# Kernel optimization log

Measured on AMD Instinct MI355X. Metric: run time of the kernel, lower is better.

The kernel has to match this reference:

```python
import math
import jax
import jax.numpy as jnp
from jax import lax

D_MODEL = 1024
BATCH = 4
SEQ = 8192
DEPTH = 4
DEC_BATCH = 16
DEC_SEQ = 64
PAST_LEN = 4096

CHUNK = 64
N_MIXERS = 4
Q_BLOCK = 128
NORM_EPS = 1e-6
ROPE_THETA = 10000.0
NEG_INF = -1e30
D_FF = 4 * D_MODEL

S5_GROUP = 16
S5_GROUPS = D_MODEL // S5_GROUP
S5_STATE = 64
S5_SCAN_BLOCK = 128
S5_DT_MIN = 1e-3
S5_DT_MAX = 1e-1

DIFF_HEADS = 8
DIFF_DH = D_MODEL // (2 * DIFF_HEADS)
DIFF_LAYER = 1
LAMBDA_INIT = 0.8 - 0.6 * math.exp(-0.3 * DIFF_LAYER)

MLA_HEADS = 16
MLA_Q_RANK = 256
MLA_KV_RANK = 128
MLA_NOPE = 64
MLA_ROPE = 32
MLA_V = 64
MLA_SCALE = (MLA_NOPE + MLA_ROPE) ** -0.5

SGU_CHUNK = 128
SGU_WIDTH = 2 * D_MODEL
SGU_GROUPS = 8
SGU_GDIM = SGU_WIDTH // SGU_GROUPS


def rmsnorm(x, g):
    xf = x.astype(jnp.float32)
    y = xf * lax.rsqrt(jnp.mean(xf * xf, axis=-1, keepdims=True) + NORM_EPS)
    return (y * g.astype(jnp.float32)).astype(x.dtype)


def modulate(x, g, shift, scale):
    return rmsnorm(x, g) * (1.0 + scale[:, None, :]) + shift[:, None, :]


def rope(x, pos):
    half = x.shape[-1] // 2
    inv_freq = ROPE_THETA ** (-jnp.arange(half, dtype=jnp.float32) / half)
    ang = pos.astype(jnp.float32)[:, None] * inv_freq[None, :]
    cos = jnp.cos(ang)[:, None, :]
    sin = jnp.sin(ang)[:, None, :]
    xf = x.astype(jnp.float32)
    x1, x2 = xf[..., :half], xf[..., half:]
    return jnp.concatenate([x1 * cos - x2 * sin, x1 * sin + x2 * cos], axis=-1).astype(x.dtype)


def block_causal_sweep(fn, q_parts, seq_len):
    nb = seq_len // Q_BLOCK
    key_chunk = jnp.arange(seq_len) // CHUNK

    def to_blocks(a):
        return jnp.moveaxis(a.reshape((a.shape[0], nb, Q_BLOCK) + a.shape[2:]), 1, 0)

    def body(args):
        j, qs = args
        q_chunk = (j * Q_BLOCK + jnp.arange(Q_BLOCK)) // CHUNK
        mask = key_chunk[None, :] <= q_chunk[:, None]
        return fn(qs, mask)

    out = lax.map(body, (jnp.arange(nb), tuple(to_blocks(a) for a in q_parts)))
    out = jnp.moveaxis(out, 0, 1)
    return out.reshape((out.shape[0], seq_len) + out.shape[3:])


def _lin_combine(e1, e2):
    a1, b1 = e1
    a2, b2 = e2
    return a1 * a2, a2 * b1 + b2


def s5_mixer(h, h0_re, h0_im, a_re, a_im, b_re, b_im, c_re, c_im, d, log_dt, w_glu_a, w_glu_b):
    B, L, _ = h.shape
    f32 = jnp.float32
    lam = lax.complex(a_re.astype(f32), a_im.astype(f32))
    dt = jnp.exp(log_dt.astype(f32))[:, None]
    a_bar = jnp.exp(lam * dt)
    b_bar = ((a_bar - 1.0) / lam)[..., None] * lax.complex(b_re.astype(f32), b_im.astype(f32))
    c_mat = lax.complex(c_re.astype(f32), c_im.astype(f32))
    u = h.astype(f32).reshape(B, L, S5_GROUPS, S5_GROUP)
    if h0_re is None:
        h0 = jnp.zeros((B, S5_GROUPS, S5_STATE), jnp.complex64)
    else:
        h0 = lax.complex(h0_re.astype(f32), h0_im.astype(f32))
    T = S5_SCAN_BLOCK if L % S5_SCAN_BLOCK == 0 else L
    ub = jnp.moveaxis(u.reshape(B, L // T, T, S5_GROUPS, S5_GROUP), 1, 0)

    def block(hc, u_blk):
        bu = jnp.einsum('gpc,btgc->btgp', b_bar, u_blk.astype(jnp.complex64))
        bu = bu.at[:, 0].add(a_bar * hc)
        a = jnp.broadcast_to(a_bar, bu.shape)
        _, hs = lax.associative_scan(_lin_combine, (a, bu), axis=1)
        y = jnp.real(jnp.einsum('gcp,btgp->btgc', c_mat, hs))
        return hs[:, -1], y

    h_last, ys = lax.scan(block, h0, ub)
    y = jnp.moveaxis(ys, 0, 1).reshape(B, L, D_MODEL) + d.astype(f32) * h.astype(f32)
    z = jax.nn.gelu(y).astype(h.dtype)
    out = (z @ w_glu_a) * jax.nn.sigmoid(z @ w_glu_b)
    return out, jnp.real(h_last).astype(h.dtype), jnp.imag(h_last).astype(h.dtype)


def diff_core(q, k, v, lam, mask):
    s = jnp.einsum('bqhcd,bkhcd->bhcqk', q, k, preferred_element_type=jnp.float32) * (DIFF_DH ** -0.5)
    if mask is not None:
        s = jnp.where(mask, s, NEG_INF)
    p = jax.nn.softmax(s, axis=-1)
    a = p[:, :, 0] - lam * p[:, :, 1]
    return jnp.einsum('bhqk,bkhe->bqhe', a, v).astype(v.dtype)


def diff_attn_mixer(h, pos, cache_k, cache_v, w_qkv, lq1, lk1, lq2, lk2, g_sub, w_o):
    B, L, _ = h.shape
    q, k, v = jnp.split(h @ w_qkv, 3, axis=-1)
    q = rope(q.reshape(B, L, 2 * DIFF_HEADS, DIFF_DH), pos).reshape(B, L, DIFF_HEADS, 2, DIFF_DH)
    k = rope(k.reshape(B, L, 2 * DIFF_HEADS, DIFF_DH), pos).reshape(B, L, DIFF_HEADS, 2, DIFF_DH)
    v = v.reshape(B, L, DIFF_HEADS, 2 * DIFF_DH)
    f32 = jnp.float32
    lam = (jnp.exp(jnp.sum(lq1.astype(f32) * lk1.astype(f32)))
           - jnp.exp(jnp.sum(lq2.astype(f32) * lk2.astype(f32))) + LAMBDA_INIT)
    if cache_k is None:
        o = block_causal_sweep(lambda qs, m: diff_core(qs[0], k, v, lam, m), (q,), L)
    else:
        P = cache_k.shape[1]
        k_all = jnp.concatenate([cache_k.reshape(B, P, DIFF_HEADS, 2, DIFF_DH), k], axis=1)
        v_all = jnp.concatenate([cache_v, v], axis=1)
        o = diff_core(q, k_all, v_all, lam, None)
    o = rmsnorm(o, g_sub) * (1.0 - LAMBDA_INIT)
    out = o.reshape(B, L, D_MODEL) @ w_o
    return out, k.reshape(B, L, DIFF_HEADS, 2 * DIFF_DH), v


def mla_core(q_nope, q_rope, k_nope, k_rope, v, mask):
    s = (jnp.einsum('bqhn,bkhn->bhqk', q_nope, k_nope, preferred_element_type=jnp.float32)
         + jnp.einsum('bqhe,bke->bhqk', q_rope, k_rope, preferred_element_type=jnp.float32)) * MLA_SCALE
    if mask is not None:
        s = jnp.where(mask, s, NEG_INF)
    p = jax.nn.softmax(s, axis=-1)
    return jnp.einsum('bhqk,bkhv->bqhv', p, v).astype(v.dtype)


def mla_mixer(h, pos, cache_ckv, cache_krope, w_dq, g_q, w_uq, w_dkv, g_kv, w_uk, w_uv, w_o):
    B, L, _ = h.shape
    q = (rmsnorm(h @ w_dq, g_q) @ w_uq).reshape(B, L, MLA_HEADS, MLA_NOPE + MLA_ROPE)
    q_nope = q[..., :MLA_NOPE]
    q_rope = rope(q[..., MLA_NOPE:], pos)
    kv = h @ w_dkv
    ckv = rmsnorm(kv[..., :MLA_KV_RANK], g_kv)
    krope = rope(kv[..., None, MLA_KV_RANK:], pos)[:, :, 0]
    if cache_ckv is None:
        ckv_all, krope_all = ckv, krope
    else:
        ckv_all = jnp.concatenate([cache_ckv, ckv], axis=1)
        krope_all = jnp.concatenate([cache_krope, krope], axis=1)
    k_nope = jnp.einsum('bkr,rhn->bkhn', ckv_all, w_uk)
    v = jnp.einsum('bkr,rhv->bkhv', ckv_all, w_uv)
    if cache_ckv is None:
        o = block_causal_sweep(lambda qs, m: mla_core(qs[0], qs[1], k_nope, krope_all, v, m),
                               (q_nope, q_rope), L)
    else:
        o = mla_core(q_nope, q_rope, k_nope, krope_all, v, None)
    out = o.reshape(B, L, MLA_HEADS * MLA_V) @ w_o
    return out, ckv, krope


def sgu_mixer(h, w_in, g_v, w_s, b_s, w_out):
    B, L, _ = h.shape
    u, v = jnp.split(jax.nn.gelu(h @ w_in), 2, axis=-1)
    v = rmsnorm(v, g_v)
    T = min(L, SGU_CHUNK)
    vb = v.reshape(B, L // T, T, SGU_GROUPS, SGU_GDIM)
    w = jnp.tril(w_s[:, :T, :T])
    sv = jnp.einsum('gts,bnsgd->bntgd', w, vb) + b_s[:, :T].T[:, :, None]
    out = (u * sv.reshape(B, L, SGU_WIDTH)) @ w_out
    return out, v


def sq_relu_mlp(h, w_up, w_down):
    return jnp.square(jax.nn.relu(h @ w_up)) @ w_down


def run_trunk(x, c, pos, past, p):
    new = {}
    cond = jax.nn.silu(c)
    for i in range(DEPTH):
        mod = cond @ p['w_ada'][i] + p['b_ada'][i]
        sh1, sc1, gt1, sh2, sc2, gt2 = jnp.split(mod, 6, axis=-1)
        h = modulate(x, p['g_mix'][i], sh1, sc1)
        kind = i % N_MIXERS
        if kind == 0:
            h0_re = None if past is None else past['s5_re']
            h0_im = None if past is None else past['s5_im']
            out, new['s5_re'], new['s5_im'] = s5_mixer(
                h, h0_re, h0_im, p['s5_a_re'], p['s5_a_im'], p['s5_b_re'], p['s5_b_im'],
                p['s5_c_re'], p['s5_c_im'], p['s5_d'], p['s5_log_dt'], p['s5_w_glu_a'], p['s5_w_glu_b'])
        elif kind == 1:
            ck = None if past is None else past['diff_k']
            cv = None if past is None else past['diff_v']
            out, new['diff_k'], new['diff_v'] = diff_attn_mixer(
                h, pos, ck, cv, p['diff_w_qkv'], p['diff_lambda_q1'], p['diff_lambda_k1'],
                p['diff_lambda_q2'], p['diff_lambda_k2'], p['diff_g_sub'], p['diff_w_o'])
        elif kind == 2:
            cc = None if past is None else past['mla_ckv']
            cr = None if past is None else past['mla_krope']
            out, new['mla_ckv'], new['mla_krope'] = mla_mixer(
                h, pos, cc, cr, p['mla_w_dq'], p['mla_g_q'], p['mla_w_uq'], p['mla_w_dkv'],
                p['mla_g_kv'], p['mla_w_uk'], p['mla_w_uv'], p['mla_w_o'])
        else:
            out, new['sgu_v'] = sgu_mixer(h, p['sgu_w_in'], p['sgu_g_v'], p['sgu_w_s'],
                                          p['sgu_b_s'], p['sgu_w_out'])
        x = x + (1.0 + gt1)[:, None, :] * out
        h = modulate(x, p['g_ffn'][i], sh2, sc2)
        x = x + (1.0 + gt2)[:, None, :] * sq_relu_mlp(h, p['w_up'][i], p['w_down'][i])
    return rmsnorm(x, p['g_final']), new


def setup_inputs(seed: int = 0) -> dict:
    key = jax.random.key(seed)
    keys = list(jax.random.split(key, 64))
    f32 = jnp.float32
    counter = [0]

    def nxt():
        k = keys[counter[0]]
        counter[0] += 1
        return k

    def nrm(shape, scale=1.0):
        return jax.random.normal(nxt(), shape, f32) * scale

# ... rest of the reference not shown
```

## Files before the change

kernel.hip:

```cpp
#include <hip/hip_runtime.h>
#include <hip/hip_cooperative_groups.h>
#include <stdint.h>
#include <stdio.h>
namespace cg = cooperative_groups;

#ifndef MK_SINGLE
#define MK_SINGLE 1
#endif

typedef unsigned short bf16_t;
typedef __attribute__((ext_vector_type(8))) short bf16x8;
typedef __attribute__((ext_vector_type(4))) short s16x4;
typedef __attribute__((ext_vector_type(4))) unsigned u32x4;
typedef __attribute__((ext_vector_type(16))) float f32x16;
typedef __bf16 bf2_t __attribute__((ext_vector_type(2)));
typedef float fl2_t __attribute__((ext_vector_type(2)));
#define DI __device__ __forceinline__
#define MFMA(a, b, c) __builtin_amdgcn_mfma_f32_32x32x16_bf16((a), (b), (c), 0, 0, 0)

constexpr int NTP = 32768, NTS = 1024, NT = 33792;
constexpr int SLK = 4160;
constexpr int KROWS = 99328;
constexpr float NORM_EPS = 1e-6f;
constexpr float LAMBDA_INIT = 0.35550906759096933f;
// ... 93 lines not shown
    ra[i] = *(const uint4*)(af(lr + 32 * i, 0) + lc);
    rb[i] = *(const uint4*)(bf(lr + 32 * i, 0) + lc);
  }
#pragma unroll
  for (int i = 0; i < 4; ++i) {
    *(uint4*)(sA + (lr + 32 * i) * LST + lc) = ra[i];
    *(uint4*)(sB + (lr + 32 * i) * LST + lc) = rb[i];
  }
  __syncthreads();
  for (int kt = 0; kt < nkt; ++kt) {
    const bool more = (kt + 1 < nkt);
    if (more) {
#pragma unroll
      for (int i = 0; i < 4; ++i) {
        ra[i] = *(const uint4*)(af(lr + 32 * i, kt + 1) + lc);
        rb[i] = *(const uint4*)(bf(lr + 32 * i, kt + 1) + lc);
      }
    }
    const bf16_t* pa = sA + (kt & 1) * 128 * LST + (wm * 64 + r) * LST + h * 8;
    const bf16_t* pb = sB + (kt & 1) * 128 * LST + (wn * 64 + r) * LST + h * 8;
#pragma unroll
    for (int ks = 0; ks < 4; ++ks) {
      bf16x8 a0 = *(const bf16x8*)(pa + ks * 16);
      bf16x8 a1 = *(const bf16x8*)(pa + 32 * LST + ks * 16);
      bf16x8 b0 = *(const bf16x8*)(pb + ks * 16);
      bf16x8 b1 = *(const bf16x8*)(pb + 32 * LST + ks * 16);
      acc[0][0] = MFMA(a0, b0, acc[0][0]);
      acc[0][1] = MFMA(a0, b1, acc[0][1]);
      acc[1][0] = MFMA(a1, b0, acc[1][0]);
      acc[1][1] = MFMA(a1, b1, acc[1][1]);
    }
    if (more) {
      const int nb = ((kt + 1) & 1) * 128 * LST;
#pragma unroll
      for (int i = 0; i < 4; ++i) {
        *(uint4*)(sA + nb + (lr + 32 * i) * LST + lc) = ra[i];
        *(uint4*)(sB + nb + (lr + 32 * i) * LST + lc) = rb[i];
      }
    }
    __syncthreads();
  }
#pragma unroll
  for (int mi = 0; mi < 2; ++mi)
#pragma unroll
    for (int g = 0; g < 4; ++g) {
      float4 v0 = {acc[mi][0][4 * g], acc[mi][0][4 * g + 1], acc[mi][0][4 * g + 2], acc[mi][0][4 * g + 3]};
      float4 v1 = {acc[mi][1][4 * g], acc[mi][1][4 * g + 1], acc[mi][1][4 * g + 2], acc[mi][1][4 * g + 3]};
      epi(wm * 64 + mi * 32 + 8 * g + 4 * h, wn * 64 + r, v0, v1);
      __builtin_amdgcn_sched_barrier(0);
    }
}


template <class AF, class BF, class EPI>
DI void gemm_tile256(bf16_t* smem, AF af, BF bf, int nkt, EPI epi) {
  const int tid = threadIdx.x, lane = tid & 63, wave = tid >> 6;
  const int wm = wave >> 1, wn = wave & 1, r = lane & 31, h = lane >> 5;
  bf16_t* sA = smem;
  bf16_t* sB = smem + 256 * LST;
  f32x16 acc[4][2];
#pragma unroll
  for (int a = 0; a < 4; ++a)
#pragma unroll
    for (int b = 0; b < 2; ++b)
#pragma unroll
      for (int i = 0; i < 16; ++i) acc[a][b][i] = 0.f;
  const int lr = tid >> 3, lc = (tid & 7) * 8;
  u32x4 rg[12];
#pragma unroll
  for (int i = 0; i < 8; ++i) rg[i] = *(const u32x4*)(af(lr + 32 * i, 0) + lc);
#pragma unroll
  for (int i = 0; i < 4; ++i) rg[8 + i] = *(const u32x4*)(bf(lr + 32 * i, 0) + lc);
  for (int kt = 0; kt < nkt; ++kt) {
    __syncthreads();
#pragma unroll
    for (int i = 0; i < 8; ++i) *(u32x4*)(sA + (lr + 32 * i) * LST + lc) = rg[i];
#pragma unroll
    for (int i = 0; i < 4; ++i) *(u32x4*)(sB + (lr + 32 * i) * LST + lc) = rg[8 + i];
    __syncthreads();
    if (kt + 1 < nkt) {
#pragma unroll
      for (int i = 0; i < 8; ++i) rg[i] = *(const u32x4*)(af(lr + 32 * i, kt + 1) + lc);
#pragma unroll
      for (int i = 0; i < 4; ++i) rg[8 + i] = *(const u32x4*)(bf(lr + 32 * i, kt + 1) + lc);
    }
    const bf16_t* pa = sA + (wm * 128 + r) * LST + h * 8;
    const bf16_t* pb = sB + (wn * 64 + r) * LST + h * 8;
#pragma unroll
    for (int ks = 0; ks < 4; ++ks) {
      const bf16x8 b0 = *(const bf16x8*)(pb + ks * 16);
      const bf16x8 b1 = *(const bf16x8*)(pb + 32 * LST + ks * 16);
#pragma unroll
      for (int mi = 0; mi < 4; ++mi) {
        const bf16x8 a = *(const bf16x8*)(pa + mi * 32 * LST + ks * 16);
        acc[mi][0] = MFMA(a, b0, acc[mi][0]);
        acc[mi][1] = MFMA(a, b1, acc[mi][1]);
      }
    }
  }
  __syncthreads();
#pragma unroll
  for (int mi = 0; mi < 4; ++mi)
#pragma unroll
    for (int g = 0; g < 4; ++g) {
      float4 v0 = {acc[mi][0][4 * g], acc[mi][0][4 * g + 1], acc[mi][0][4 * g + 2], acc[mi][0][4 * g + 3]};
      float4 v1 = {acc[mi][1][4 * g], acc[mi][1][4 * g + 1], acc[mi][1][4 * g + 2], acc[mi][1][4 * g + 3]};
      epi(wm * 128 + mi * 32 + 8 * g + 4 * h, wn * 64 + r, v0, v1);
      __builtin_amdgcn_sched_barrier(0);
    }
}

template <bool SPLIT, class EPI>
DI void run_gemm256(bf16_t* smem, const bf16_t* A, int lda, const bf16_t* B, int ldb, int mtiles, int ntiles, int nkt, EPI epi) {
  const int T = mtiles * ntiles, G = gridDim.x;
  int full = T, S = 1;
  if (SPLIT) {
    const int R = T % G;
    if (R > 0) {
      full = T - R;
      S = 16;
      while (S > 1 && (S * R > G || S > nkt)) S >>= 1;
    }
  }
  const int items = full + (T - full) * S;
  for (int it = blockIdx.x; it < items; it += G) {
    int t = it, k0 = 0, nk = nkt; bool part = false;
    if (it >= full) { const int j = it - full; t = full + j / S; nk = nkt / S; k0 = (j % S) * nk; part = (S > 1); }
    const int mt = t / ntiles, nt = t % ntiles;
    const bf16_t* a0 = A + (long)mt * 256 * lda + k0 * 64;
    const bf16_t* b0 = B + (long)nt * 128 * ldb + k0 * 64;
    gemm_tile256(smem, [=](int r, int kt) { return a0 + (long)r * lda + kt * 64; }, [=](int r, int kt) { return b0 + (long)r * ldb + kt * 64; }, nk,
                 [=](int row0, int col, float4 v0, float4 v1) { epi(mt * 256 + row0, nt * 128 + col, v0, v1, part); });
  }
}

DI float f4get(const float4& v, int j) { return j == 0 ? v.x : (j == 1 ? v.y : (j == 2 ? v.z : v.w)); }

template <class F>
DI void prep_w(bf16_t* dst, int K, int N, int ld, F colsrc) {
  const long total = (long)N * (K / 8);
  for (long idx = (long)blockIdx.x * 256 + threadIdx.x; idx < total; idx += (long)gridDim.x * 256) {
    const int n = (int)(idx % N);
    const int kg = (int)(idx / N);
    const float* s = colsrc(n);
    uint4 o = {0u, 0u, 0u, 0u};
    if (s) {
      s += (long)kg * 8 * ld;
      float v0 = s[0], v1 = s[(long)ld], v2 = s[2l * ld], v3 = s[3l * ld], v4 = s[4l * ld], v5 = s[5l * ld], v6 = s[6l * ld], v7 = s[7l * ld];
      o.x = pack2(v0, v1); o.y = pack2(v2, v3); o.z = pack2(v4, v5); o.w = pack2(v6, v7);
    }
    *(uint4*)(dst + (long)n * K + kg * 8) = o;
  }
}

DI void phase0(const P& p, float* smf) {
  unsigned char* ws = p.ws;
  const int gt = blockIdx.x * 256 + threadIdx.x, gs = gridDim.x * 256;
  {
    float* modp = (float*)(ws + W_MODP);
    for (int it = blockIdx.x; it < 768; it += gridDim.x) {
      const int kc = it / 96, ch = it % 96;
      __syncthreads();
      for (int e = threadIdx.x; e < 20 * 128; e += 256) {
        const int m = e >> 7, k = e & 127;
        const float c = (m < 4) ? p.in[2][m * 1024 + kc * 128 + k] : p.in[3][(m - 4) * 1024 + kc * 128 + k];
        smf[k * 20 + m] = c / (1.f + __expf(-c));
      }
      __syncthreads();
      const int n = ch * 256 + threadIdx.x;
      const int layer = n / 6144, col = n % 6144;
      const float* w = p.in[10] + ((long)(layer * 1024 + kc * 128)) * 6144 + col;
      float acc[20];
#pragma unroll
      for (int m = 0; m < 20; ++m) acc[m] = 0.f;
      for (int k = 0; k < 128; ++k) {
        const float wv = w[(long)k * 6144];
#pragma unroll
        for (int m = 0; m < 20; ++m) acc[m] += smf[k * 20 + m] * wv;
      }
#pragma unroll
      for (int m = 0; m < 20; ++m) modp[(long)(kc * 20 + m) * 24576 + n] = acc[m];
    }
  }
  {
    float2* ap = (float2*)(ws + W_AP);
    for (int idx = gt; idx < 64 * 65 * 64; idx += gs) {
      const int g = idx / (65 * 64), tau = (idx / 64) % 65, pp = idx & 63;
      const float dt = expf(p.in[24][g]);
      const float are = p.in[17][g * 64 + pp], aim = p.in[18][g * 64 + pp];
      const float mag = expf(are * dt * (float)tau);
      double t = (double)aim * (double)dt * (double)tau * 0.15915494309189535;
      t -= __builtin_rint(t);
      const float ft = (float)t;
      ap[idx] = make_float2(mag * __builtin_amdgcn_cosf(ft), mag * __builtin_amdgcn_sinf(ft));
    }
    float2* bb = (float2*)(ws + W_BBAR);
    for (int idx = gt; idx < 64 * 64 * 16; idx += gs) {
      const int g = idx / 1024, pp = (idx >> 4) & 63;
      const float dt = expf(p.in[24][g]);
      const float are = p.in[17][g * 64 + pp], aim = p.in[18][g * 64 + pp];
      const float mag = expf(are * dt);
      double t = (double)aim * (double)dt * 0.15915494309189535;
      t -= __builtin_rint(t);
      const float ft = (float)t;
      const float nr = mag * __builtin_amdgcn_cosf(ft) - 1.f, ni = mag * __builtin_amdgcn_sinf(ft);
      const float den = are * are + aim * aim;
      const float qr = (nr * are + ni * aim) / den, qi = (ni * are - nr * aim) / den;
      const float br = p.in[19][idx], bi = p.in[20][idx];
      bb[idx] = make_float2(qr * br - qi * bi, qr * bi + qi * br);
    }
  }
  if (gt == 0) {
    float s1 = 0.f, s2 = 0.f;
    for (int i = 0; i < 64; ++i) { s1 += p.in[28][i] * p.in[29][i]; s2 += p.in[30][i] * p.in[31][i]; }
    *(float*)(ws + W_LAM) = expf(s1) - expf(s2) + LAMBDA_INIT;
  }
  {
    bf16_t* w1 = (bf16_t*)(ws + W_WS1);
    bf16_t* w2 = (bf16_t*)(ws + W_WS2);
    const float* wsrc = p.in[44];
    for (int idx = gt; idx < 8 * 128 * 128; idx += gs) {
      const int g = idx >> 14, t = (idx >> 7) & 127, s = idx & 127;
      w1[idx] = f2bf(s <= t ? wsrc[idx] : 0.f);
      const int tt = t & 63, ss = s & 63;
      w2[idx] = f2bf(((t >> 6) == (s >> 6) && ss <= tt) ? wsrc[(g * 128 + tt) * 128 + ss] : 0.f);
    }
  }
  for (int l = 0; l < 4; ++l) {
    const float* up = p.in[14] + (long)l * 1024 * 4096;
    prep_w((bf16_t*)(ws + W_WUP) + (long)l * 4096 * 1024, 1024, 4096, 4096, [=](int n) { return up + n; });
    const float* dn = p.in[15] + (long)l * 4096 * 1024;
    prep_w((bf16_t*)(ws + W_WDN) + (long)l * 1024 * 4096, 4096, 1024, 1024, [=](int n) { return dn + n; });
  }
  {
    const float* ga = p.in[25]; const float* gb = p.in[26];
    prep_w((bf16_t*)(ws + W_GLU), 1024, 2048, 1024, [=](int n) { const int sp = n >> 6, w = n & 63; return ((w < 32) ? ga : gb) + sp * 32 + (w & 31); });
    const float* s = p.in[27];
    prep_w((bf16_t*)(ws + W_QKV), 1024, 3072, 3072, [=](int n) { return s + n; });
    const float* s2 = p.in[33];
    prep_w((bf16_t*)(ws + W_DWO), 1024, 1024, 1024, [=](int n) { return s2 + n; });
    const float* dq = p.in[34];
    prep_w((bf16_t*)(ws + W_MD), 1024, 256, 256, [=](int n) { return dq + n; });
    const float* dkv = p.in[37];
    prep_w((bf16_t*)(ws + W_MD) + 256 * 1024, 1024, 256, 160, [=](int n) -> const float* {
      if (n < 128) return dkv + n;
      const int w = n - 128;
      if (w < 16) return dkv + 128 + w;
      if (w >= 32 && w < 48) return dkv + 144 + (w - 32);
      return nullptr;
    });
    const float* uq = p.in[36];
    prep_w((bf16_t*)(ws + W_MUQ), 256, 1536, 1536, [=](int n) {
      if (n < 1024) return uq + (n >> 6) * 96 + (n & 63);
      const int sp = (n - 1024) >> 6, w = (n - 1024) & 63, half = w >> 5, ix = w & 31;
      const int head = sp * 2 + (ix >> 4), i = ix & 15;
      return uq + head * 96 + 64 + half * 16 + i;
    });
    const float* uk = p.in[39]; const float* uv = p.in[40];
    prep_w((bf16_t*)(ws + W_MUKV), 128, 2048, 1024, [=](int n) { return n < 1024 ? uk + n : uv + (n - 1024); });
    const float* mwo = p.in[41];
    prep_w((bf16_t*)(ws + W_MWO), 1024, 1024, 1024, [=](int n) { return mwo + n; });
    const float* sin_ = p.in[42];
    prep_w((bf16_t*)(ws + W_SIN), 1024, 4096, 4096, [=](int n) { return sin_ + n; });
    const float* sout = p.in[46];
    prep_w((bf16_t*)(ws + W_SOUT), 2048, 1024, 1024, [=](int n) { return sout + n; });
  }
}

DI void phase1(const P& p) {
  unsigned char* ws = p.ws;
  const int gt = blockIdx.x * 256 + threadIdx.x, gs = gridDim.x * 256;
  {
    const float* modp = (const float*)(ws + W_MODP);
    float* mod = (float*)(ws + W_MOD);
    for (int idx = gt; idx < 20 * 24576; idx += gs) {
      const int n = idx % 24576;
      float s = p.in[11][n];
#pragma unroll
      for (int kc = 0; kc < 8; ++kc) s += modp[(long)kc * 20 * 24576 + idx];
      mod[idx] = s;
    }
  }
  const float2* ap = (const float2*)(ws + W_AP);
  const float2* bb = (const float2*)(ws + W_BBAR);
  const float* cre = p.in[21]; const float* cim = p.in[22];
  {
    bf16_t* E = (bf16_t*)(ws + W_E);
    for (int idx = gt; idx < 64 * 16 * 2048; idx += gs) {
      const int g = idx >> 15, co = (idx >> 11) & 15, j = idx & 2047;
      float v = 0.f;
      if (j < 1024) {
        const int tau = 63 - (j >> 4), ci = j & 15;
        for (int pp = 0; pp < 64; ++pp) {
          const float2 a = ap[(g * 65 + tau) * 64 + pp];
          const float2 b = bb[(g * 64 + pp) * 16 + ci];
          const float cr = cre[(g * 16 + co) * 64 + pp], cimv = cim[(g * 16 + co) * 64 + pp];
          const float abr = a.x * b.x - a.y * b.y, abi = a.x * b.y + a.y * b.x;
          v += cr * abr - cimv * abi;
        }
        if (tau == 0 && co == ci) v += p.in[23][g * 16 + co];
      }
      E[idx] = f2bf(v);
    }
    bf16_t* CH = (bf16_t*)(ws + W_CH);
    for (int idx = gt; idx < 64 * 1024 * 128; idx += gs) {
      const int g = idx >> 17, m = (idx >> 7) & 1023, q = idx & 127;
      const int t = m >> 4, co = m & 15, pp = q & 63;
      const float2 a = ap[(g * 65 + t + 1) * 64 + pp];
      const float cr = cre[(g * 16 + co) * 64 + pp], cimv = cim[(g * 16 + co) * 64 + pp];
      const float zr = cr * a.x - cimv * a.y, zi = cr * a.y + cimv * a.x;
      CH[idx] = f2bf(q < 64 ? zr : -zi);
    }
    bf16_t* ME = (bf16_t*)(ws + W_MEND);
    for (int idx = gt; idx < 64 * 128 * 1024; idx += gs) {
      const int g = idx >> 17, q = (idx >> 10) & 127, k = idx & 1023;
      const int s = k >> 4, c = k & 15, pp = q & 63;
      const float2 a = ap[(g * 65 + 63 - s) * 64 + pp];
      const float2 b = bb[(g * 64 + pp) * 16 + c];
      ME[idx] = f2bf(q < 64 ? (a.x * b.x - a.y * b.y) : (a.x * b.y + a.y * b.x));
// ... 86 lines not shown
  const bf16_t* ME = (const bf16_t*)(p.ws + W_MEND);
  float* sloc = (float*)(p.ws + W_BIG + B_SLOC);
  for (int t = blockIdx.x; t < 64 * 5; t += gridDim.x) {
    const int g = t / 5, mi = t % 5;
    const bf16_t* a0 = HG + (long)(g * 640 + mi * 128) * 1152;
    const bf16_t* b0 = ME + (long)g * 128 * 1024;
    float* o = sloc + (long)(g * 640 + mi * 128) * 128;
    gemm_tile(smem, [=](int r, int kt) { return a0 + (long)r * 1152 + kt * 64; }, [=](int r, int kt) { return b0 + (long)r * 1024 + kt * 64; }, 16,
              [=](int row0, int col, float4 v0, float4 v1) {
#pragma unroll
                for (int j = 0; j < 4; ++j) {
                  o[(long)(row0 + j) * 128 + col] = f4get(v0, j);
                  o[(long)(row0 + j) * 128 + col + 32] = f4get(v1, j);
                }
              });
  }
}

DI void phase_s5b(const P& p, bf16_t* smem) {
  const bf16_t* HG = (const bf16_t*)(p.ws + W_BIG + B_HG);
  const bf16_t* E = (const bf16_t*)(p.ws + W_E);
  const bf16_t* CH = (const bf16_t*)(p.ws + W_CH);
  bf16_t* Z = (bf16_t*)(p.ws + W_BIG + B_Z);
  for (int t = blockIdx.x; t < 64 * 5 * 8; t += gridDim.x) {
    const int g = t / 40, mi = (t % 40) >> 3, j = 7 - (t & 7);
    const int nE = 2 * j + 2;
    const bf16_t* a0 = HG + (long)(g * 640 + mi * 128) * 1152;
    const bf16_t* e0 = E + (long)g * 16 * 2048;
    const bf16_t* c0 = CH + ((long)g * 1024 + j * 128) * 128;
    gemm_tile(smem,
              [=](int r, int kt) { const int k = kt < nE ? kt : 16 + kt - nE; return a0 + (long)r * 1152 + k * 64; },
              [=](int r, int kt) -> const bf16_t* {
                if (kt < nE) { const int tt = 8 * j + (r >> 4), co = r & 15; return e0 + co * 2048 + (63 - tt) * 16 + kt * 64; }
                return c0 + (long)r * 128 + (kt - nE) * 64;
              },
              nE + 2,
              [=](int row0, int col, float4 v0, float4 v1) {
#pragma unroll
                for (int q = 0; q < 4; ++q) {
                  const int n = mi * 128 + row0 + q;
                  if (n < 528) {
                    const int c0_ = col, c1_ = col + 32;
                    const long tok0 = (long)n * 64 + 8 * j + (c0_ >> 4), tok1 = (long)n * 64 + 8 * j + (c1_ >> 4);
                    Z[tok0 * 1024 + g * 16 + (c0_ & 15)] = f2bf(gelu_t(f4get(v0, q)));
                    Z[tok1 * 1024 + g * 16 + (c1_ & 15)] = f2bf(gelu_t(f4get(v1, q)));
                  }
                }
              });
  }
}

template <class EPI>
DI void run_gemm(bf16_t* smem, const bf16_t* A, int lda, const bf16_t* B, int ldb, int mtiles, int ntiles, int nkt, EPI epi) {
  for (int t = blockIdx.x; t < mtiles * ntiles; t += gridDim.x) {
    const int mt = t / ntiles, nt = t % ntiles;
    const bf16_t* a0 = A + (long)mt * 128 * lda;
    const bf16_t* b0 = B + (long)nt * 128 * ldb;
    gemm_tile(smem, [=](int r, int kt) { return a0 + (long)r * lda + kt * 64; }, [=](int r, int kt) { return b0 + (long)r * ldb + kt * 64; }, nkt,
              [=](int row0, int col, float4 v0, float4 v1) { epi(mt * 128 + row0, nt * 128 + col, v0, v1); });
  }
}

DI void resid_add(const P& p, const float* gate, int row0, int col, float4 v0, float4 v1, bool part) {
  const float* gb = gate + (long)batch_of(row0) * 24576;
  const float g0 = 1.f + gb[col], g1 = 1.f + gb[col + 32];
  if (part) {
#pragma unroll
    for (int j = 0; j < 4; ++j) {
      float* x = p.out + (long)(row0 + j) * 1024;
      atomicAdd(x + col, g0 * f4get(v0, j));
      atomicAdd(x + col + 32, g1 * f4get(v1, j));
    }
  } else {
#pragma unroll
    for (int j = 0; j < 4; ++j) {
      float* x = p.out + (long)(row0 + j) * 1024;
      x[col] += g0 * f4get(v0, j);
      x[col + 32] += g1 * f4get(v1, j);
    }
  }
}

DI void phase_glu(const P& p, bf16_t* smem) {
  const float* gate = mod_ptr(p, 0, 2);
  run_gemm256<false>(smem, (const bf16_t*)(p.ws + W_BIG + B_Z), 1024, (const bf16_t*)(p.ws + W_GLU), 1024, 132, 16, 16,
           [=](int row0, int col, float4 v0, float4 v1, bool) {
             const int oc = (col >> 6) * 32 + (col & 31);
             const float g0 = 1.f + gate[(long)batch_of(row0) * 24576 + oc];
#pragma unroll
             for (int j = 0; j < 4; ++j) {
               float* x = p.out + (long)(row0 + j) * 1024 + oc;
               *x += g0 * f4get(v0, j) * sigmoid_f(f4get(v1, j));
             }
           });
}

DI void phase_mlp_up(const P& p, bf16_t* smem, int layer) {
  bf16_t* act = (bf16_t*)(p.ws + W_BIG + B_ACT);
  run_gemm256<false>(smem, (const bf16_t*)(p.ws + W_H), 1024, (const bf16_t*)(p.ws + W_WUP) + (long)layer * 4096 * 1024, 1024, 132, 32, 16,
           [=](int row0, int col, float4 v0, float4 v1, bool) {
#pragma unroll
             for (int j = 0; j < 4; ++j) {
               const float a = fmaxf(f4get(v0, j), 0.f), b = fmaxf(f4get(v1, j), 0.f);
               act[(long)(row0 + j) * 4096 + col] = f2bf(a * a);
               act[(long)(row0 + j) * 4096 + col + 32] = f2bf(b * b);
             }
           });
// ... 174 lines not shown
               const int head = sp * 2 + (ix >> 4), i = ix & 15;
               const float invf = exp2f(-(float)i * (13.287712379549449f / 16.f));
#pragma unroll
               for (int j = 0; j < 4; ++j) {
                 const int row = row0 + j;
                 float c, s;
                 rope_cs(pos_of(row), invf, c, s);
                 const float x1 = f4get(v0, j), x2 = f4get(v1, j);
                 QM[(long)row * 1536 + head * 96 + 64 + i] = f2bf((x1 * c - x2 * s) * qscale);
                 QM[(long)row * 1536 + head * 96 + 80 + i] = f2bf((x1 * s + x2 * c) * qscale);
               }
             }
           });
  run_gemm(smem, (const bf16_t*)(big + B_CKV), 128, (const bf16_t*)(p.ws + W_MUKV), 128, 776, 16, 2,
           [=](int row0, int col, float4 v0, float4 v1) {
             if (col < 1024) {
#pragma unroll
               for (int j = 0; j < 4; ++j) {
                 KN[(long)(row0 + j) * 1024 + col] = f2bf(f4get(v0, j));
                 KN[(long)(row0 + j) * 1024 + col + 32] = f2bf(f4get(v1, j));
               }
             } else {
               const int vc = col - 1024;
               long base; int Lk, key;
               if (row0 < NTP) { const int b = row0 >> 13; key = row0 & 8191; Lk = 8192; base = (long)b * 1024 * 8192; }
               else { const int b = (row0 - NTP) / SLK; key = (row0 - NTP) - b * SLK; Lk = SLK; base = 4l * 1024 * 8192 + (long)b * 1024 * SLK; }
               store_t4(VT + base + (long)vc * Lk + vperm_key(key), v0);
               store_t4(VT + base + (long)(vc + 32) * Lk + vperm_key(key), v1);
             }
           });
}

DI void phase_sgu_in(const P& p, bf16_t* smem) {
  unsigned char* big = p.ws + W_BIG;
  bf16_t* U = (bf16_t*)(big + B_U);
  bf16_t* VR = (bf16_t*)(big + B_VRAW);
  run_gemm256<false>(smem, (const bf16_t*)(p.ws + W_H), 1024, (const bf16_t*)(p.ws + W_SIN), 1024, 132, 32, 16,
           [=](int row0, int col, float4 v0, float4 v1, bool) {
             bf16_t* dst = (col < 2048) ? U + col : VR + (col - 2048);
#pragma unroll
             for (int j = 0; j < 4; ++j) {
               dst[(long)(row0 + j) * 2048] = f2bf(gelu_t(f4get(v0, j)));
               dst[(long)(row0 + j) * 2048 + 32] = f2bf(gelu_t(f4get(v1, j)));
             }
           });
}

DI void phase_sgu_norm(const P& p, float* smf) {
  unsigned char* big = p.ws + W_BIG;
  const bf16_t* VR = (const bf16_t*)(big + B_VRAW);
  bf16_t* VTS = (bf16_t*)(big + B_VTS);
  const float* gv = p.in[43];
  const int lane = threadIdx.x & 63, wave = threadIdx.x >> 6;
  for (int c64 = blockIdx.x; c64 < 528; c64 += gridDim.x) {
    __syncthreads();
    for (int s = wave; s < 64; s += 4) {
      const bf16_t* rowp = VR + (long)(c64 * 64 + s) * 2048;
      float ss = 0.f;
#pragma unroll
      for (int i = 0; i < 4; ++i) {
        const uint4 q = *(const uint4*)(rowp + lane * 8 + 512 * i);
        const unsigned w[4] = {q.x, q.y, q.z, q.w};
#pragma unroll
        for (int e = 0; e < 4; ++e) {
          const float a = __uint_as_float(w[e] << 16), b = __uint_as_float(w[e] & 0xffff0000u);
          ss += a * a + b * b;
        }
      }
      ss = wave_sum(ss);
      if (lane == 0) smf[s] = rsqrtf(ss * (1.f / 2048.f) + NORM_EPS);
    }
    __syncthreads();
    for (int task = threadIdx.x; task < 512 * 8; task += 256) {
      const int d4 = (task & 511) * 4, sg = task >> 9;
      const float4 g4 = *(const float4*)(gv + d4);
      float v[8][4];
#pragma unroll
      for (int j = 0; j < 8; ++j) {
        const int s = sg * 8 + j;
        const uint2 q = *(const uint2*)(VR + (long)(c64 * 64 + s) * 2048 + d4);
        const float rs = smf[s];
        v[j][0] = __uint_as_float(q.x << 16) * rs * g4.x;
        v[j][1] = __uint_as_float(q.x & 0xffff0000u) * rs * g4.y;
        v[j][2] = __uint_as_float(q.y << 16) * rs * g4.z;
        v[j][3] = __uint_as_float(q.y & 0xffff0000u) * rs * g4.w;
        if (c64 >= 512) *(float4*)(p.out + O_SGV + (long)((c64 - 512) * 64 + s) * 2048 + d4) = make_float4(v[j][0], v[j][1], v[j][2], v[j][3]);
      }
#pragma unroll
      for (int e = 0; e < 4; ++e) {
        uint4 o = {pack2(v[0][e], v[1][e]), pack2(v[2][e], v[3][e]), pack2(v[4][e], v[5][e]), pack2(v[6][e], v[7][e])};
        *(uint4*)(VTS + ((long)c64 * 2048 + d4 + e) * 64 + sg * 8) = o;
      }
    }
  }
}

DI void phase_sgu_spatial(const P& p, bf16_t* smem) {
  unsigned char* big = p.ws + W_BIG;
  const bf16_t* U = (const bf16_t*)(big + B_U);
  const bf16_t* VTS = (const bf16_t*)(big + B_VTS);
  bf16_t* G = (bf16_t*)(big + B_G);
  const float* bs = p.in[45];
  for (int t = blockIdx.x; t < 264 * 16; t += gridDim.x) {
    const int mt = t >> 4, g = (t >> 1) & 7, dt = t & 1;
    const bf16_t* a0 = (const bf16_t*)(p.ws + (mt < 256 ? W_WS1 : W_WS2)) + g * 128 * 128;
    const bf16_t* b0 = VTS + ((long)mt * 2 * 2048 + g * 256 + dt * 128) * 64;
    const bool prompt = mt < 256;
    gemm_tile(smem, [=](int r, int kt) { return a0 + r * 128 + kt * 64; }, [=](int r, int kt) { return b0 + (long)kt * 2048 * 64 + r * 64; }, 2,
              [=](int row0, int col, float4 v0, float4 v1) {
                const int gc = g * 256 + dt * 128 + col;
#pragma unroll
                for (int j = 0; j < 4; ++j) {
                  const int tr = row0 + j;
                  const float bias = bs[g * 128 + (prompt ? tr : (tr & 63))];
                  const long o = (long)(mt * 128 + tr) * 2048 + gc;
                  G[o] = f2bf(bf2f(U[o]) * (f4get(v0, j) + bias));
                  G[o + 32] = f2bf(bf2f(U[o + 32]) * (f4get(v1, j) + bias));
                }
              });
  }
}

DI void phase_final_norm(const P& p) {
  const int lane = threadIdx.x & 63;
  const int wv = blockIdx.x * 4 + (threadIdx.x >> 6), nwv = gridDim.x * 4;
  const float* gam = p.in[16];
  for (int row = wv; row < NT; row += nwv) {
    float* x = p.out + (long)row * 1024;
    float4 v[4];
    float ss = 0.f;
#pragma unroll
    for (int i = 0; i < 4; ++i) {
      v[i] = *(const float4*)(x + lane * 4 + 256 * i);
      ss += v[i].x * v[i].x + v[i].y * v[i].y + v[i].z * v[i].z + v[i].w * v[i].w;
    }
    ss = wave_sum(ss);
    const float rinv = rsqrtf(ss * (1.f / 1024.f) + NORM_EPS);
#pragma unroll
    for (int i = 0; i < 4; ++i) {
      const int col = lane * 4 + 256 * i;
      const float4 g4 = *(const float4*)(gam + col);
      *(float4*)(x + col) = make_float4(v[i].x * rinv * g4.x, v[i].y * rinv * g4.y, v[i].z * rinv * g4.z, v[i].w * rinv * g4.w);
    }
  }
}

DI bf16x8 pack8(const f32x16& x, int s) {
  unsigned a = pack2(x[8 * s], x[8 * s + 1]), b = pack2(x[8 * s + 2], x[8 * s + 3]), c = pack2(x[8 * s + 4], x[8 * s + 5]), d = pack2(x[8 * s + 6], x[8 * s + 7]);
  uint4 u = {a, b, c, d};
  return __builtin_bit_cast(bf16x8, u);
}

template <bool MLA>
DI void phase_attn(const P& p, bf16_t* smem) {
  constexpr int NKS = MLA ? 6 : 4;
  constexpr int NDT = MLA ? 2 : 4;
  constexpr int NLD = MLA ? 9 : 8;
  unsigned char* big = p.ws + W_BIG;
  const bf16_t* Q = (const bf16_t*)(big + (MLA ? B_QM : B_QB));
  const bf16_t* KK = (const bf16_t*)(big + (MLA ? B_KN : B_KB));
  const bf16_t* KR = (const bf16_t*)(big + B_KR);
  const bf16_t* VT = (const bf16_t*)(big + (MLA ? B_VTM : B_VTD));
  bf16_t* OB = (bf16_t*)(big + (MLA ? B_OBM : B_OB));
  const float lam = *(const float*)(p.ws + W_LAM);
  const float* gsub = p.in[32];
  const int tid = threadIdx.x, lane = tid & 63, wave = tid >> 6;
  const int wp = wave >> 1, wq = wave & 1, r = lane & 31, hh = lane >> 5;
  constexpr int L_K0 = 0, L_K1 = 4608, L_KR = 9216, L_V0 = MLA ? 11776 : 9216, L_V1 = 16384;
  for (int it = blockIdx.x; it < 4224; it += gridDim.x) {
    int b, hx, qrow0, ntiles, Lk; long R0, vbase;
    if (it < 128) {
      b = it >> 3; hx = it & 7; qrow0 = NTP + b * 64; ntiles = 65; Lk = SLK;
      R0 = (long)NTP + (long)b * SLK; vbase = 4l * 1024 * 8192 + (long)b * 1024 * SLK;
    } else {
      const int i = it - 128; const int qc = 127 - (i >> 5); b = (i & 31) >> 3; hx = i & 7;
      qrow0 = b * 8192 + qc * 64; ntiles = qc + 1; Lk = 8192; R0 = (long)b * 8192; vbase = (long)b * 1024 * 8192;
    }
    bf16x8 qf[NKS];
    {
      const long qr = (long)(qrow0 + wq * 32 + r);
      const bf16_t* qp = MLA ? Q + qr * 1536 + (hx * 2 + wp) * 96 + 8 * hh : Q + qr * 1024 + (hx * 2 + wp) * 64 + 8 * hh;
#pragma unroll
      for (int ks = 0; ks < NKS; ++ks) qf[ks] = *(const bf16x8*)(qp + ks * 16);
    }
    f32x16 O[NDT];
#pragma unroll
    for (int d = 0; d < NDT; ++d)
#pragma unroll
      for (int i = 0; i < 16; ++i) O[d][i] = 0.f;
    float m_run = -1e30f, l_run = 0.f;
    u32x4 ld[NLD];
#define ATT_GLOAD(KT)                                                                                                   \
  {                                                                                                                     \
    const long kr0 = R0 + (long)(KT) * 64;                                                                              \
    _Pragma("unroll") for (int j = 0; j < 4; ++j) {                                                                     \
      const int c = j >> 1, id = tid + 256 * (j & 1), key = id >> 3, ch = id & 7;                                       \
      ld[j] = *(const u32x4*)(KK + (kr0 + key) * 1024 + (hx * 2 + c) * 64 + ch * 8);                                    \
    }                                                                                                                   \
    if (!MLA) {                                                                                                         \
      _Pragma("unroll") for (int i = 0; i < 4; ++i) {                                                                   \
        const int id = tid + 256 * i, dv = id >> 3, ch = id & 7;                                                        \
        ld[4 + i] = *(const u32x4*)(VT + vbase + (long)(hx * 128 + dv) * Lk + (KT) * 64 + ch * 8);                      \
      }                                                                                                                 \
    } else {                                                                                                            \
      _Pragma("unroll") for (int j = 0; j < 4; ++j) {                                                                   \
        const int c = j >> 1, id = tid + 256 * (j & 1), dv = id >> 3, ch = id & 7;                                      \
        ld[4 + j] = *(const u32x4*)(VT + vbase + (long)((hx * 2 + c) * 64 + dv) * Lk + (KT) * 64 + ch * 8);             \
      }                                                                                                                 \
      ld[NLD - 1] = *(const u32x4*)(KR + (kr0 + (tid >> 2)) * 32 + (tid & 3) * 8);                                      \
    }                                                                                                                   \
  }
#define ATT_SWRITE()                                                                                                    \
  {                                                                                                                     \
    _Pragma("unroll") for (int j = 0; j < 4; ++j) {                                                                     \
      const int c = j >> 1, id = tid + 256 * (j & 1), key = id >> 3, ch = id & 7;                                       \
      *(u32x4*)(smem + (c ? L_K1 : L_K0) + key * LST + ch * 8) = ld[j];                                                 \
    }                                                                                                                   \
    if (!MLA) {                                                                                                         \
      _Pragma("unroll") for (int i = 0; i < 4; ++i) {                                                                   \
        const int id = tid + 256 * i, dv = id >> 3, ch = id & 7;                                                        \
        *(u32x4*)(smem + L_V0 + dv * LST + ch * 8) = ld[4 + i];                                                         \
      }                                                                                                                 \
    } else {                                                                                                            \
      _Pragma("unroll") for (int j = 0; j < 4; ++j) {                                                                   \
        const int c = j >> 1, id = tid + 256 * (j & 1), dv = id >> 3, ch = id & 7;                                      \
        *(u32x4*)(smem + (c ? L_V1 : L_V0) + dv * LST + ch * 8) = ld[4 + j];                                            \
      }                                                                                                                 \
      *(u32x4*)(smem + L_KR + (tid >> 2) * 40 + (tid & 3) * 8) = ld[NLD - 1];                                           \
// ... 46 lines not shown
#pragma unroll
      for (int k2 = 0; k2 < 4; ++k2) {
        const bf16x8 pf = pack8(st[k2 >> 1], k2 & 1);
#pragma unroll
        for (int d = 0; d < NDT; ++d) {
          const bf16x8 va = *(const bf16x8*)(sV + (d * 32 + r) * LST + 16 * k2 + 8 * hh);
          O[d] = MFMA(va, pf, O[d]);
        }
      }
    }
    const float ltot = l_run + __shfl_xor(l_run, 32);
    const float linv = 1.f / ltot;
    const long orow = (long)(qrow0 + wq * 32 + r);
    if (MLA) {
#pragma unroll
      for (int d = 0; d < NDT; ++d)
#pragma unroll
        for (int g = 0; g < 4; ++g) {
          uint2 o = {pack2(O[d][4 * g] * linv, O[d][4 * g + 1] * linv), pack2(O[d][4 * g + 2] * linv, O[d][4 * g + 3] * linv)};
          *(uint2*)(OB + orow * 1024 + (hx * 2 + wp) * 64 + d * 32 + 8 * g + 4 * hh) = o;
        }
    } else {
      float* xs = (float*)smem;
      __syncthreads();
      if (wp == 1) {
#pragma unroll
        for (int d = 0; d < NDT; ++d)
#pragma unroll
          for (int i = 0; i < 16; ++i) xs[(wq * 64 + d * 16 + i) * 64 + lane] = O[d][i] * linv;
      }
      __syncthreads();
      if (wp == 0) {
        float ss = 0.f;
#pragma unroll
        for (int d = 0; d < NDT; ++d)
#pragma unroll
          for (int i = 0; i < 16; ++i) {
            const float o = O[d][i] * linv - lam * xs[(wq * 64 + d * 16 + i) * 64 + lane];
            O[d][i] = o; ss += o * o;
          }
        ss += __shfl_xor(ss, 32);
        const float rinv = rsqrtf(ss * (1.f / 128.f) + NORM_EPS) * (1.f - LAMBDA_INIT);
#pragma unroll
        for (int d = 0; d < NDT; ++d)
#pragma unroll
          for (int g = 0; g < 4; ++g) {
            const int dv = d * 32 + 8 * g + 4 * hh;
            const float4 gs4 = *(const float4*)(gsub + dv);
            uint2 o = {pack2(O[d][4 * g] * rinv * gs4.x, O[d][4 * g + 1] * rinv * gs4.y), pack2(O[d][4 * g + 2] * rinv * gs4.z, O[d][4 * g + 3] * rinv * gs4.w)};
            *(uint2*)(OB + orow * 1024 + hx * 128 + dv) = o;
          }
      }
    }
  }
}


#define XB_TMO      128
#define XB_XCNT(j)  (256  + 64 * (j))
#define XB_XSUB(j)  (1280 + 64 * (j))
#define XB_XGEN(j)  (2304 + 64 * (j))
#define XB_TOP      3328
#define XB_TOPGEN   3392
#define XCD_BAR_WORDS 3456
#define XB_SPIN_CAP (1u << 22)
#define LAS __attribute__((address_space(3)))
DI unsigned xb_ld(unsigned* p) { return __hip_atomic_load(p, __ATOMIC_RELAXED, __HIP_MEMORY_SCOPE_AGENT); }
DI unsigned xb_add(unsigned* p, unsigned v) { return __hip_atomic_fetch_add(p, v, __ATOMIC_RELAXED, __HIP_MEMORY_SCOPE_AGENT); }
DI unsigned xb_xcc_id() { return (unsigned)__builtin_amdgcn_s_getreg((3 << 11) | 20) & 0xFu; }
#define XB_SPIN(cond, bar) do { unsigned _sp = 0; while (cond) { __builtin_amdgcn_s_sleep(1); \
    if ((++_sp & 255u) == 0u) { if (xb_ld(&(bar)[XB_TMO])) break; if (_sp > XB_SPIN_CAP) { atomicAdd(&(bar)[XB_TMO], 1u); break; } } } } while (0)
struct XcdBarrier { unsigned* bar; unsigned x; volatile LAS unsigned* st; };
DI XcdBarrier xcd_barrier_post(unsigned* bar, volatile LAS unsigned* st) {
  XcdBarrier b; b.bar = bar; b.x = xb_xcc_id(); b.st = st;
  if (threadIdx.x == 0) (void)xb_add(&bar[XB_XCNT(b.x)], 1u);
  return b;
}
DI void xcd_barrier_complete(unsigned* bar, unsigned x, unsigned& nloc, unsigned& nx) {
  const unsigned G = gridDim.x * gridDim.y * gridDim.z;
  unsigned sum, cnt, mine, sp = 0u;
  for (;;) {
    sum = 0u; cnt = 0u; mine = 0u;
#pragma unroll
    for (unsigned j = 0; j < 16; ++j) { const unsigned c = xb_ld(&bar[XB_XCNT(j)]); sum += c; cnt += (c > 0u) ? 1u : 0u; mine = (j == x) ? c : mine; }
    if (sum == G) break;
    __builtin_amdgcn_s_sleep(1);
    if ((++sp & 255u) == 0u) { if (xb_ld(&bar[XB_TMO])) break; if (sp > XB_SPIN_CAP) { atomicAdd(&bar[XB_TMO], 1u); break; } }
  }
  nloc = mine > 0u ? mine : 1u; nx = cnt > 0u ? cnt : 1u;
}
DI void xcd_barrier(const XcdBarrier& b) {
  asm volatile("s_waitcnt vmcnt(0)" ::: "memory");
  __syncthreads();
  if (threadIdx.x == 0) {
    unsigned* bar = b.bar;
    __builtin_amdgcn_s_waitcnt(0);
    unsigned nloc = b.st[0], nx = b.st[1];
    if (nloc == 0u) { xcd_barrier_complete(bar, b.x, nloc, nx); b.st[0] = nloc; b.st[1] = nx; }
    const unsigned old = xb_add(&bar[XB_XSUB(b.x)], 1u);
    const unsigned gen = old / nloc;
    if (old + 1u == (gen + 1u) * nloc) {
      __builtin_amdgcn_fence(__ATOMIC_RELEASE, "agent");
      asm volatile("s_waitcnt vmcnt(0)" ::: "memory");
      const unsigned og = xb_add(&bar[XB_TOP], 1u);
      const unsigned tg = og / nx;
      if (og + 1u == (tg + 1u) * nx) xb_add(&bar[XB_TOPGEN], 1u);
      else XB_SPIN(xb_ld(&bar[XB_TOPGEN]) == tg, bar);
      __builtin_amdgcn_fence(__ATOMIC_ACQUIRE, "agent");
      xb_add(&bar[XB_XGEN(b.x)], 1u);
      asm volatile("s_waitcnt vmcnt(0)" ::: "memory");
    } else {
      XB_SPIN(xb_ld(&bar[XB_XGEN(b.x)]) == gen, bar);
      __builtin_amdgcn_fence(__ATOMIC_ACQUIRE, "agent");
      asm volatile("s_waitcnt vmcnt(0)" ::: "memory");
    }
  }
  __syncthreads();
}

constexpr int NPH = 35;
__global__ void __launch_bounds__(256, 2) mk_forward(P p) {
  __shared__ __attribute__((aligned(16))) unsigned char smem_raw[73728];
  cg::grid_group grid = cg::this_grid();
  __shared__ uint4 xb_words;
  if (threadIdx.x == 0) xb_words = make_uint4(0u, 0u, 0u, 0u);
  __syncthreads();
  XcdBarrier xb;
  xb.bar = (unsigned*)(p.ws + W_CTRL); xb.x = 0; xb.st = (volatile LAS unsigned*)&xb_words;
  if (p.hi - p.lo > 1) xb = xcd_barrier_post((unsigned*)(p.ws + W_CTRL), (volatile LAS unsigned*)&xb_words);
  bf16_t* smem = (bf16_t*)smem_raw;
  float* smf = (float*)smem_raw;
  unsigned char* big = p.ws + W_BIG;
  int ph = 0;
#ifdef PROBE_DUP_UP
#define PROBE_UP(l) __syncthreads(); phase_mlp_up(p, smem, l)
#else
#define PROBE_UP(l)
#endif
#ifdef PROBE_DUP_ATTN
#define PROBE_AT(m) __syncthreads(); phase_attn<m>(p, smem)
#else
#define PROBE_AT(m)
#endif
#ifndef ONLY_PH
#define ONLY_PH -1
#endif
#define PH(...) { if ((ONLY_PH < 0 || ph == ONLY_PH) && ph >= p.lo && ph < p.hi) { __VA_ARGS__; } ++ph; if (ph > p.lo && ph < p.hi) { if (ph == 1) grid.sync(); else xcd_barrier(xb); } }
  PH(phase0(p, smf))
  PH(phase1(p))
  PH(phase_modulate<1>(p, 0, 0))
  PH(phase_s5a(p, smem))
  PH(phase_s5_carry(p))
  PH(phase_s5b(p, smem))
  PH(phase_glu(p, smem))
  PH(phase_modulate<0>(p, 0, 1))
  PH(phase_mlp_up(p, smem, 0); PROBE_UP(0))
  PH(phase_mlp_down(p, smem, 0))
  PH(phase_modulate<0>(p, 1, 0))
  PH(phase_qkv(p, smem))
  PH(phase_attn<false>(p, smem); PROBE_AT(false))
  PH(phase_proj_resid(p, smem, (const bf16_t*)(big + B_OB), 1024, (const bf16_t*)(p.ws + W_DWO), 1))
  PH(phase_modulate<0>(p, 1, 1))
  PH(phase_mlp_up(p, smem, 1); PROBE_UP(1))
  PH(phase_mlp_down(p, smem, 1))
  PH(phase_modulate<0>(p, 2, 0))
  PH(phase_mla_down(p, smem))
  PH(phase_mla_norm(p))
  PH(phase_mla_up(p, smem))
  PH(phase_attn<true>(p, smem); PROBE_AT(true))
  PH(phase_proj_resid(p, smem, (const bf16_t*)(big + B_OBM), 1024, (const bf16_t*)(p.ws + W_MWO), 2))
  PH(phase_modulate<0>(p, 2, 1))
  PH(phase_mlp_up(p, smem, 2); PROBE_UP(2))
  PH(phase_mlp_down(p, smem, 2))
  PH(phase_modulate<0>(p, 3, 0))
  PH(phase_sgu_in(p, smem))
  PH(phase_sgu_norm(p, smf))
  PH(phase_sgu_spatial(p, smem))
  PH(phase_proj_resid(p, smem, (const bf16_t*)(big + B_G), 2048, (const bf16_t*)(p.ws + W_SOUT), 3))
  PH(phase_modulate<0>(p, 3, 1))
  PH(phase_mlp_up(p, smem, 3); PROBE_UP(3))
  PH(phase_mlp_down(p, smem, 3))
  PH(phase_final_norm(p))
#undef PH
}

extern "C" void kernel_launch(void* const* d_in, const int* in_sizes, int n_in, void* d_out, int out_size, void* d_ws, size_t ws_size,
                              hipStream_t stream) {
  static int grid_blocks = 0;
  if (!grid_blocks) {
    int dev = 0, cus = 0, per_cu = 0;
    hipGetDevice(&dev);
    hipDeviceGetAttribute(&cus, hipDeviceAttributeMultiprocessorCount, dev);
    hipOccupancyMaxActiveBlocksPerMultiprocessor(&per_cu, mk_forward, 256, 0);
    if (per_cu < 1) per_cu = 1;
    if (per_cu > 2) per_cu = 2;
    grid_blocks = cus * per_cu;
    if (ws_size < WS_NEED) fprintf(stderr, "kernel_launch: workspace too small: %zu < %zu\n", ws_size, (size_t)WS_NEED);
  }
  P p{};
  for (int i = 0; i < 47; ++i) p.in[i] = (const float*)d_in[i];
// ... 16 lines not shown
```

Measured before the change: 9.494 ms.

## Remap GEMM tiles per XCD, add atomic work queue for attention, split SGU norm

GEMM loops remap the block index so consecutive tiles land on the same XCD, which should improve L2 reuse. The 256-row tile loader switches from lambdas to 32-bit offset arithmetic to cut address math. Attention now takes its items from a per-head atomic queue, and each block first drains the head that matches its XCD, for dynamic load balance and locality. The SGU v-normalisation phase splits each chunk into four column quarters to expose more parallelism, at the cost of recomputing the row norms four times. Probe macros (REP_M, REP_W, DUPMASK) are added but default to off; the new attention counters depend on being zeroed in the control workspace.

```diff
diff --git a/kernel.hip b/kernel.hip
--- a/kernel.hip
+++ b/kernel.hip
@@ -169,8 +169,8 @@
 }
 
 
-template <class AF, class BF, class EPI>
-DI void gemm_tile256(bf16_t* smem, AF af, BF bf, int nkt, EPI epi) {
+template <class EPI>
+DI void gemm_tile256(bf16_t* smem, const bf16_t* __restrict__ Ab, int lda, const bf16_t* __restrict__ Bb, int ldb, int nkt, EPI epi) {
   const int tid = threadIdx.x, lane = tid & 63, wave = tid >> 6;
   const int wm = wave >> 1, wn = wave & 1, r = lane & 31, h = lane >> 5;
   bf16_t* sA = smem;
@@ -184,10 +184,12 @@
       for (int i = 0; i < 16; ++i) acc[a][b][i] = 0.f;
   const int lr = tid >> 3, lc = (tid & 7) * 8;
   u32x4 rg[12];
-#pragma unroll
-  for (int i = 0; i < 8; ++i) rg[i] = *(const u32x4*)(af(lr + 32 * i, 0) + lc);
-#pragma unroll
-  for (int i = 0; i < 4; ++i) rg[8 + i] = *(const u32x4*)(bf(lr + 32 * i, 0) + lc);
+  unsigned offa = (unsigned)(lr * lda + lc), offb = (unsigned)(lr * ldb + lc);
+  const unsigned sta = 32u * lda, stb = 32u * ldb;
+#pragma unroll
+  for (int i = 0; i < 8; ++i) rg[i] = *(const u32x4*)(Ab + (offa + i * sta));
+#pragma unroll
+  for (int i = 0; i < 4; ++i) rg[8 + i] = *(const u32x4*)(Bb + (offb + i * stb));
   for (int kt = 0; kt < nkt; ++kt) {
     __syncthreads();
 #pragma unroll
@@ -196,10 +198,11 @@
     for (int i = 0; i < 4; ++i) *(u32x4*)(sB + (lr + 32 * i) * LST + lc) = rg[8 + i];
     __syncthreads();
     if (kt + 1 < nkt) {
-#pragma unroll
-      for (int i = 0; i < 8; ++i) rg[i] = *(const u32x4*)(af(lr + 32 * i, kt + 1) + lc);
-#pragma unroll
-      for (int i = 0; i < 4; ++i) rg[8 + i] = *(const u32x4*)(bf(lr + 32 * i, kt + 1) + lc);
+      offa += 64u; offb += 64u;
+#pragma unroll
+      for (int i = 0; i < 8; ++i) rg[i] = *(const u32x4*)(Ab + (offa + i * sta));
+#pragma unroll
+      for (int i = 0; i < 4; ++i) rg[8 + i] = *(const u32x4*)(Bb + (offb + i * stb));
     }
     const bf16_t* pa = sA + (wm * 128 + r) * LST + h * 8;
     const bf16_t* pb = sB + (wn * 64 + r) * LST + h * 8;
@@ -240,13 +243,14 @@
     }
   }
   const int items = full + (T - full) * S;
-  for (int it = blockIdx.x; it < items; it += G) {
+  const int vb = ((G & 7) == 0) ? (int)((blockIdx.x & 7) * (G >> 3) + (blockIdx.x >> 3)) : (int)blockIdx.x;
+  for (int it = vb; it < items; it += G) {
     int t = it, k0 = 0, nk = nkt; bool part = false;
     if (it >= full) { const int j = it - full; t = full + j / S; nk = nkt / S; k0 = (j % S) * nk; part = (S > 1); }
     const int mt = t / ntiles, nt = t % ntiles;
     const bf16_t* a0 = A + (long)mt * 256 * lda + k0 * 64;
     const bf16_t* b0 = B + (long)nt * 128 * ldb + k0 * 64;
-    gemm_tile256(smem, [=](int r, int kt) { return a0 + (long)r * lda + kt * 64; }, [=](int r, int kt) { return b0 + (long)r * ldb + kt * 64; }, nk,
+    gemm_tile256(smem, a0, lda, b0, ldb, nk,
                  [=](int row0, int col, float4 v0, float4 v1) { epi(mt * 256 + row0, nt * 128 + col, v0, v1, part); });
   }
 }
@@ -275,6 +279,11 @@
   const int gt = blockIdx.x * 256 + threadIdx.x, gs = gridDim.x * 256;
   {
     float* modp = (float*)(ws + W_MODP);
+#ifndef REP_M
+#define REP_M 1
+#endif
+#pragma unroll 1
+    for (int rep = 0; rep < REP_M; ++rep)
     for (int it = blockIdx.x; it < 768; it += gridDim.x) {
       const int kc = it / 96, ch = it % 96;
       __syncthreads();
@@ -343,6 +352,11 @@
       w2[idx] = f2bf(((t >> 6) == (s >> 6) && ss <= tt) ? wsrc[(g * 128 + tt) * 128 + ss] : 0.f);
     }
   }
+#ifndef REP_W
+#define REP_W 1
+#endif
+#pragma unroll 1
+  for (int rep = 0; rep < REP_W; ++rep) {
   for (int l = 0; l < 4; ++l) {
     const float* up = p.in[14] + (long)l * 1024 * 4096;
     prep_w((bf16_t*)(ws + W_WUP) + (long)l * 4096 * 1024, 1024, 4096, 4096, [=](int n) { return up + n; });
@@ -382,6 +396,7 @@
     const float* sout = p.in[46];
     prep_w((bf16_t*)(ws + W_SOUT), 2048, 1024, 1024, [=](int n) { return sout + n; });
   }
+  }
 }
 
 DI void phase1(const P& p) {
@@ -574,7 +589,9 @@
 
 template <class EPI>
 DI void run_gemm(bf16_t* smem, const bf16_t* A, int lda, const bf16_t* B, int ldb, int mtiles, int ntiles, int nkt, EPI epi) {
-  for (int t = blockIdx.x; t < mtiles * ntiles; t += gridDim.x) {
+  const int G_ = gridDim.x;
+  const int vb_ = ((G_ & 7) == 0) ? (int)((blockIdx.x & 7) * (G_ >> 3) + (blockIdx.x >> 3)) : (int)blockIdx.x;
+  for (int t = vb_; t < mtiles * ntiles; t += G_) {
     const int mt = t / ntiles, nt = t % ntiles;
     const bf16_t* a0 = A + (long)mt * 128 * lda;
     const bf16_t* b0 = B + (long)nt * 128 * ldb;
@@ -855,7 +872,8 @@
   bf16_t* VTS = (bf16_t*)(big + B_VTS);
   const float* gv = p.in[43];
   const int lane = threadIdx.x & 63, wave = threadIdx.x >> 6;
-  for (int c64 = blockIdx.x; c64 < 528; c64 += gridDim.x) {
+  for (int itq = blockIdx.x; itq < 528 * 4; itq += gridDim.x) {
+    const int c64 = itq >> 2, qd = itq & 3;
     __syncthreads();
     for (int s = wave; s < 64; s += 4) {
       const bf16_t* rowp = VR + (long)(c64 * 64 + s) * 2048;
@@ -874,8 +892,8 @@
       if (lane == 0) smf[s] = rsqrtf(ss * (1.f / 2048.f) + NORM_EPS);
     }
     __syncthreads();
-    for (int task = threadIdx.x; task < 512 * 8; task += 256) {
-      const int d4 = (task & 511) * 4, sg = task >> 9;
+    for (int task = threadIdx.x; task < 128 * 8; task += 256) {
+      const int d4 = (qd * 128 + (task & 127)) * 4, sg = task >> 7;
       const float4 g4 = *(const float4*)(gv + d4);
       float v[8][4];
 #pragma unroll
@@ -954,6 +972,7 @@
   return __builtin_bit_cast(bf16x8, u);
 }
 
+DI unsigned xb_xcc_id_fwd() { return (unsigned)__builtin_amdgcn_s_getreg((3 << 11) | 20) & 0xFu; }
 template <bool MLA>
 DI void phase_attn(const P& p, bf16_t* smem) {
   constexpr int NKS = MLA ? 6 : 4;
@@ -970,13 +989,23 @@
   const int tid = threadIdx.x, lane = tid & 63, wave = tid >> 6;
   const int wp = wave >> 1, wq = wave & 1, r = lane & 31, hh = lane >> 5;
   constexpr int L_K0 = 0, L_K1 = 4608, L_KR = 9216, L_V0 = MLA ? 11776 : 9216, L_V1 = 16384;
-  for (int it = blockIdx.x; it < 4224; it += gridDim.x) {
-    int b, hx, qrow0, ntiles, Lk; long R0, vbase;
-    if (it < 128) {
-      b = it >> 3; hx = it & 7; qrow0 = NTP + b * 64; ntiles = 65; Lk = SLK;
+  __shared__ int s_item;
+  unsigned* qctr = (unsigned*)(p.ws + W_CTRL) + 3584 + (MLA ? 64 : 0);
+  const int xs = (int)(xb_xcc_id_fwd() & 7u);
+  for (int pass = 0; pass < 8; ++pass) {
+  const int hx = (xs + pass) & 7;
+  for (;;) {
+    if (tid == 0) s_item = (int)atomicAdd(&qctr[hx * 8], 1u);
+    __syncthreads();
+    const int jq = s_item;
+    __syncthreads();
+    if (jq >= 528) break;
+    int b, qrow0, ntiles, Lk; long R0, vbase;
+    if (jq < 16) {
+      b = jq; qrow0 = NTP + b * 64; ntiles = 65; Lk = SLK;
       R0 = (long)NTP + (long)b * SLK; vbase = 4l * 1024 * 8192 + (long)b * 1024 * SLK;
     } else {
-      const int i = it - 128; const int qc = 127 - (i >> 5); b = (i & 31) >> 3; hx = i & 7;
+      const int i = jq - 16; const int qc = 127 - (i >> 2); b = i & 3;
       qrow0 = b * 8192 + qc * 64; ntiles = qc + 1; Lk = 8192; R0 = (long)b * 8192; vbase = (long)b * 1024 * 8192;
     }
     bf16x8 qf[NKS];
@@ -1129,6 +1158,7 @@
           }
       }
     }
+  }
   }
 }
 
@@ -1222,7 +1252,10 @@
 #ifndef ONLY_PH
 #define ONLY_PH -1
 #endif
-#define PH(...) { if ((ONLY_PH < 0 || ph == ONLY_PH) && ph >= p.lo && ph < p.hi) { __VA_ARGS__; } ++ph; if (ph > p.lo && ph < p.hi) { if (ph == 1) grid.sync(); else xcd_barrier(xb); } }
+#ifndef DUPMASK
+#define DUPMASK 0ull
+#endif
+#define PH(...) { if ((ONLY_PH < 0 || ph == ONLY_PH) && ph >= p.lo && ph < p.hi) { __VA_ARGS__; if ((DUPMASK >> ph) & 1ull) { __syncthreads(); __VA_ARGS__; } } ++ph; if (ph > p.lo && ph < p.hi) { if (ph == 1) grid.sync(); else xcd_barrier(xb); } }
   PH(phase0(p, smf))
   PH(phase1(p))
   PH(phase_modulate<1>(p, 0, 0))
```

After: 9.303 ms. 2.0% less time.
